# Performance work log

Measured on AMD Instinct MI355X. Metric: run time of the kernel, lower is better.

## Reference

```python
"""Hybrid YOCO-style autoregressive decoder trunk (DEPTH layers, all mixers causal).

Layers 0 .. DEPTH//2-1 (mixer A): gated short convolution y = W_out(B * conv3(C * (W_in x))).
Layers DEPTH//2 .. DEPTH-1 (mixer B): native sparse attention with compressed-block,
selected-block (top-n, gathered) and sliding-window branches, merged by sigmoid gates.
All key/value-side quantities of mixer B (three K/V pairs, compressed block keys/values)
are computed ONCE from the residual stream after the last mixer-A layer and shared by
every mixer-B layer; each B layer owns its query / gate projection and output projection.
Every layer: half-step SwiGLU FFN, token mixer, half-step SwiGLU FFN (macaron); every
sub-layer is wrapped in sandwich RMSNorm and adaLN shift/scale/gate from c.
Positions: ALiBi linear penalties (no rotation) in all attention branches.

Inputs: x (BATCH, SEQ, D_MODEL), c (BATCH, D_MODEL), weights from setup_inputs().
Output: (BATCH, SEQ, D_MODEL).
"""
import jax
import jax.numpy as jnp
from jax import lax

D_MODEL = 1024
BATCH = 8
SEQ = 4096
DEPTH = 4

N_HEADS = 16
HEAD_DIM = D_MODEL // N_HEADS
N_KV_GROUPS = 4
HEADS_PER_GROUP = N_HEADS // N_KV_GROUPS
N_BRANCH = 3
CMP_LEN = 32
CMP_STRIDE = 16
CMP_HIDDEN = 4 * HEAD_DIM
SLC_LEN = 64
SLC_TOP_N = 16
WINDOW = 512
Q_BLOCK = 64
D_FF = 2816
CONV_WIDTH = 3
RMS_EPS = 1e-6
NEG_INF = -1e30
FORCE_SCORE = 1e30


def rms_norm(x, g):
    x32 = x.astype(jnp.float32)
    y = x32 * lax.rsqrt(jnp.mean(x32 * x32, axis=-1, keepdims=True) + RMS_EPS)
    return (y * g.astype(jnp.float32)).astype(x.dtype)


def masked_softmax(s, mask):
    s = jnp.where(mask, s, NEG_INF)
    m = jnp.max(s, axis=-1, keepdims=True)
    e = jnp.where(mask, jnp.exp(s - m), 0.0)
    return e / jnp.maximum(jnp.sum(e, axis=-1, keepdims=True), 1e-30)


def alibi_slopes():
    h = jnp.arange(1, N_HEADS + 1, dtype=jnp.float32)
    return jnp.exp2(-8.0 * h / N_HEADS).reshape(N_KV_GROUPS, HEADS_PER_GROUP)


def modulate_pre(x, g_pre, shift, scale):
    return rms_norm(x, g_pre) * (1.0 + scale[:, None, :]) + shift[:, None, :]


def gated_post_add(x, y, g_post, gate, weight):
    return x + weight * gate[:, None, :] * rms_norm(y, g_post)


def swiglu_ffn(h, w_in, w_out):
    g, u = jnp.split(h @ w_in, 2, axis=-1)
    return (jax.nn.silu(g) * u) @ w_out


def causal_shift(v, n):
    if n == 0:
        return v
    return jnp.pad(v[:, :-n], ((0, 0), (n, 0), (0, 0)))


def short_conv_mixer(h, w_in, conv_w, w_out):
    b_gate, c_gate, u = jnp.split(h @ w_in, 3, axis=-1)
    v = c_gate * u
    y = sum(conv_w[k] * causal_shift(v, CONV_WIDTH - 1 - k) for k in range(CONV_WIDTH))
    return (b_gate * y) @ w_out


def build_shared_kv(x, c, kv_norm_g, kv_ada_w, kv_ada_b, kv_w, cmp_pos, cmp_w1, cmp_w2):
    '''K/V side of every NSA branch, computed once from the residual stream x.'''
    B, S, _ = x.shape
    G, dh = N_KV_GROUPS, HEAD_DIM
    shift, scale = jnp.split(jax.nn.silu(c) @ kv_ada_w + kv_ada_b, 2, axis=-1)
    h = modulate_pre(x, kv_norm_g, shift, scale)
    kv = (h @ kv_w).reshape(B, S, N_BRANCH, 2, G, dh)
    kv = jnp.transpose(kv, (2, 3, 0, 4, 1, 5))
    n_cmp = (S - CMP_LEN) // CMP_STRIDE + 1
    tok = jnp.arange(n_cmp)[:, None] * CMP_STRIDE + jnp.arange(CMP_LEN)[None, :]
    blocks = kv[0][:, :, :, tok] + cmp_pos[:, None, None, None]
    blocks = blocks.reshape(2, B, G, n_cmp, CMP_LEN * dh)
    hid = jax.nn.gelu(jnp.einsum('kbgnf,kfh->kbgnh', blocks, cmp_w1))
    kv_cmp = jnp.einsum('kbgnh,khd->kbgnd', hid, cmp_w2)
    kv_slc = kv[1].reshape(2, B, G, S // SLC_LEN, SLC_LEN, dh)
    kv_win = jnp.pad(kv[2], ((0, 0), (0, 0), (0, 0), (WINDOW, 0), (0, 0)))
    return kv_cmp, kv_slc, kv_win


def nsa_mixer(h, kv_cmp, kv_slc, kv_win, w_in, w_out):
    B, S, _ = h.shape
    G, R, dh = N_KV_GROUPS, HEADS_PER_GROUP, HEAD_DIM
    f32 = jnp.float32
    proj = h @ w_in
    q = proj[..., :N_HEADS * dh].reshape(B, S, G, R, dh) * (dh ** -0.5)
    gates = jax.nn.sigmoid(proj[..., N_HEADS * dh:].astype(f32)).reshape(B, S, N_BRANCH, G, R)
    k_cmp, v_cmp = kv_cmp[0], kv_cmp[1]
    k_slc, v_slc = kv_slc[0], kv_slc[1]
    k_win, v_win = kv_win[0], kv_win[1]
    n_cmp = k_cmp.shape[2]
    n_slc = k_slc.shape[2]
    top_n = min(SLC_TOP_N, n_slc)
    cmp_start = jnp.arange(n_cmp) * CMP_STRIDE
    cmp_end = cmp_start + CMP_LEN - 1
    slc_start = jnp.arange(n_slc) * SLC_LEN
    overlap = ((cmp_start[:, None] < slc_start[None, :] + SLC_LEN)
               & (cmp_end[:, None] >= slc_start[None, :])).astype(f32)
    slopes = alibi_slopes()
    sl5 = slopes[None, :, :, None, None]
    bi = jnp.arange(B)[:, None, None, None]
    gi = jnp.arange(G)[None, :, None, None]
    blk = jnp.arange(n_slc)

    def attend_block(qi):
        q0 = qi * Q_BLOCK
        qb = lax.dynamic_slice_in_dim(q, q0, Q_BLOCK, axis=1)
        t = q0 + jnp.arange(Q_BLOCK)
        d_cmp = t[:, None] - cmp_end[None, :]
        s = jnp.einsum('bqgrd,bgnd->bgrqn', qb, k_cmp, preferred_element_type=f32)
        s = s - sl5 * d_cmp.astype(f32)
        p_cmp = masked_softmax(s, d_cmp >= 0)
        o_cmp = jnp.einsum('bgrqn,bgnd->bqgrd', p_cmp.astype(v_cmp.dtype), v_cmp)
        imp = jnp.einsum('bgrqn,nj->bgqj', p_cmp, overlap)
        cur = t // SLC_LEN
        forced = (blk[None, :] == 0) | (blk[None, :] == cur[:, None]) | (blk[None, :] == cur[:, None] - 1)
        future = slc_start[None, :] > t[:, None]
        imp = jnp.where(forced, FORCE_SCORE, jnp.where(future, NEG_INF, imp))
        _, idx = lax.top_k(imp, top_n)
        k_sel = k_slc[bi, gi, idx]
        v_sel = v_slc[bi, gi, idx]
        d_sel = t[None, None, :, None, None] - (idx[..., None] * SLC_LEN + jnp.arange(SLC_LEN))
        s = jnp.einsum('bqgrd,bgqnld->bgrqnl', qb, k_sel, preferred_element_type=f32)
        s = s - slopes[None, :, :, None, None, None] * d_sel[:, :, None].astype(f32)
        s = s.reshape(B, G, R, Q_BLOCK, top_n * SLC_LEN)
        m_sel = (d_sel >= 0)[:, :, None].reshape(B, G, 1, Q_BLOCK, top_n * SLC_LEN)
        p_sel = masked_softmax(s, m_sel).reshape(B, G, R, Q_BLOCK, top_n, SLC_LEN)
        o_sel = jnp.einsum('bgrqnl,bgqnld->bqgrd', p_sel.astype(v_sel.dtype), v_sel)
        kw = lax.dynamic_slice_in_dim(k_win, q0, WINDOW + Q_BLOCK, axis=2)
        vw = lax.dynamic_slice_in_dim(v_win, q0, WINDOW + Q_BLOCK, axis=2)
        spos = q0 - WINDOW + jnp.arange(WINDOW + Q_BLOCK)
        d_win = t[:, None] - spos[None, :]
        m_win = (d_win >= 0) & (d_win < WINDOW) & (spos[None, :] >= 0)
        s = jnp.einsum('bqgrd,bgkd->bgrqk', qb, kw, preferred_element_type=f32)
        s = s - sl5 * d_win.astype(f32)
        p_win = masked_softmax(s, m_win)
        o_win = jnp.einsum('bgrqk,bgkd->bqgrd', p_win.astype(vw.dtype), vw)
        g = lax.dynamic_slice_in_dim(gates, q0, Q_BLOCK, axis=1)
        o = (g[:, :, 0, :, :, None] * o_cmp.astype(f32)
             + g[:, :, 1, :, :, None] * o_sel.astype(f32)
             + g[:, :, 2, :, :, None] * o_win.astype(f32))
        return o.astype(h.dtype)

    o = lax.map(attend_block, jnp.arange(S // Q_BLOCK))
    o = jnp.moveaxis(o, 0, 1).reshape(B, S, N_HEADS * dh)
    return o @ w_out


def setup_inputs(seed: int = 0) -> dict:
    key = jax.random.key(seed)
    ks = jax.random.split(key, 20)
    f32 = jnp.float32
    D = D_MODEL
    n_a = DEPTH // 2
    n_b = DEPTH - n_a
    kv_cols = N_BRANCH * 2 * N_KV_GROUPS * HEAD_DIM

    def dense(k, shape, fan_in):
        return jax.random.normal(k, shape, f32) * fan_in ** -0.5

    def small(k, shape, s):
        return jax.random.normal(k, shape, f32) * s

    return {
        "x": jax.random.normal(ks[0], (BATCH, SEQ, D), f32),
        "c": jax.random.normal(ks[1], (BATCH, D), f32),
        "ada_w": dense(ks[2], (DEPTH, D, 9 * D), D),
        "ada_b": small(ks[3], (DEPTH, 9 * D), 0.01),
        "norm_g": 1.0 + small(ks[4], (DEPTH, 3, 2, D), 0.05),
        "ffn_w_in": dense(ks[5], (DEPTH, 2, D, 2 * D_FF), D),
        "ffn_w_out": dense(ks[6], (DEPTH, 2, D_FF, D), D_FF),
        "a_w_in": dense(ks[7], (n_a, D, 3 * D), D),
        "a_conv": dense(ks[8], (n_a, CONV_WIDTH, D), CONV_WIDTH),
        "a_w_out": dense(ks[9], (n_a, D, D), D),
        "kv_norm_g": 1.0 + small(ks[10], (D,), 0.05),
        "kv_ada_w": dense(ks[11], (D, 2 * D), D),
        "kv_ada_b": small(ks[12], (2 * D,), 0.01),
        "kv_w": dense(ks[13], (D, kv_cols), D),
        "cmp_pos": small(ks[14], (2, CMP_LEN, HEAD_DIM), 0.1),
        "cmp_w1": dense(ks[15], (2, CMP_LEN * HEAD_DIM, CMP_HIDDEN), CMP_LEN * HEAD_DIM),
        "cmp_w2": dense(ks[16], (2, CMP_HIDDEN, HEAD_DIM), CMP_HIDDEN),
        "b_w_in": dense(ks[17], (n_b, D, N_HEADS * HEAD_DIM + N_BRANCH * N_HEADS), D),
        "b_w_out": dense(ks[18], (n_b, N_HEADS * HEAD_DIM, D), N_HEADS * HEAD_DIM),
    }


def reference(x, c, ada_w, ada_b, norm_g, ffn_w_in, ffn_w_out, a_w_in, a_conv, a_w_out,
              kv_norm_g, kv_ada_w, kv_ada_b, kv_w, cmp_pos, cmp_w1, cmp_w2, b_w_in, b_w_out):
    B = x.shape[0]
    D = x.shape[-1]
    n_a = DEPTH // 2
    kv_cmp = kv_slc = kv_win = None
    for layer in range(DEPTH):
        if layer == n_a:
            kv_cmp, kv_slc, kv_win = build_shared_kv(
                x, c, kv_norm_g, kv_ada_w, kv_ada_b, kv_w, cmp_pos, cmp_w1, cmp_w2)
        mod = (jax.nn.silu(c) @ ada_w[layer] + ada_b[layer]).reshape(B, 3, 3, D)
        g = norm_g[layer]
        h = modulate_pre(x, g[0, 0], mod[:, 0, 0], mod[:, 0, 1])
        y = swiglu_ffn(h, ffn_w_in[layer, 0], ffn_w_out[layer, 0])
        x = gated_post_add(x, y, g[0, 1], mod[:, 0, 2], 0.5)
        h = modulate_pre(x, g[1, 0], mod[:, 1, 0], mod[:, 1, 1])
        if layer < n_a:
            y = short_conv_mixer(h, a_w_in[layer], a_conv[layer], a_w_out[layer])
        else:
            y = nsa_mixer(h, kv_cmp, kv_slc, kv_win, b_w_in[layer - n_a], b_w_out[layer - n_a])
        x = gated_post_add(x, y, g[1, 1], mod[:, 1, 2], 1.0)
        h = modulate_pre(x, g[2, 0], mod[:, 2, 0], mod[:, 2, 1])
        y = swiglu_ffn(h, ffn_w_in[layer, 1], ffn_w_out[layer, 1])
        x = gated_post_add(x, y, g[2, 1], mod[:, 2, 2], 0.5)
    return x
```

## Files before the change

kernel.hip:

```cpp
#include <hip/hip_runtime.h>
#include <hip/hip_cooperative_groups.h>
#include <cstdio>
#include <cstdint>
namespace cg = cooperative_groups;
namespace pg8 {
#define PG8_LAS __attribute__((address_space(3)))
typedef unsigned short bf16_t;
typedef short bf16x8 __attribute__((ext_vector_type(8)));
typedef float f32x4 __attribute__((ext_vector_type(4)));
typedef unsigned u32x4 __attribute__((ext_vector_type(4)));
constexpr int BM = 256, BK = 64, HALF = 128, HTB = HALF * BK * 2  , STAGE_BYTES = 8 * HTB, NXCD = 8, WGM = 8;

__host__ __device__ __forceinline__ int lds_byte(int r, int c) { const int st = (r >> 4) * 2 + (c >> 5), rr = r & 15, cc = c & 31, ob = rr * 64 + cc * 2; return st * 1024 + (ob ^ (((ob >> 9) & 1) << 5)); }
__host__ __device__ __forceinline__ void stage_rc(int b, int& R, int& C) { const int st = b / 1024, sb = b % 1024, swz = sb ^ (((sb >> 9) & 1) << 5); R = (st >> 1) * 16 + swz / 64; C = (st & 1) * 32 + (swz % 64) / 2; }
__host__ __device__ __forceinline__ int perm32(int rho) { const int n = rho >> 4, i = rho & 15; return 8 * (i >> 2) + 4 * n + (i & 3); }

struct Unit { int pm, pn; };
struct Gemm { const bf16_t* A; const bf16_t* Bt; int M, N, K, lda; };

struct StaticOrder {
    int nM, nN, nwg, G, c;
    __host__ __device__ void init(int M, int N, int G_, int c_) { nM = M / BM; nN = N / BM; nwg = nM * nN; G = G_; c = c_; }
    __host__ __device__ bool next(int i, Unit& u) const {
        const long L = (long)i * G + c; if (L >= nwg) return false;
// ... 275 lines not shown
                for (int ai = 0; ai < 2; ++ai)
#pragma unroll
                    for (int m = 0; m < 4; ++m) {
                        float* gp = G + (size_t)(row0 + ai * HALF + m * 16) * 48 + col0;
#pragma unroll
                        for (int n = 0; n < 2; ++n) { f32x4 s;
#pragma unroll
                            for (int e = 0; e < 4; ++e) s[e] = frcp(1.f + fexp2(-acc[ai][0][m][n][e] * LOG2E));
                            *(f32x4*)(gp + 4 * n) = s; }
                    }
            }
        }
    }
};
struct EpiKV {
    static constexpr bool PERM = true, AFTER_DRAIN = false;
    bf16_t *KC, *KS, *KW, *VSt, *VWt;
    __device__ __forceinline__ void operator()(const f32x4 (&acc)[2][2][4][2], const Unit& u, int wr, int wc, int fr, int fq) const {
        const int br = u.pn >> 1, kv = u.pn & 1;
        const int row0 = u.pm * BM + wr * 64 + fr, b = row0 >> 12;
        const int d0 = (wc & 1) * 32 + 8 * fq;
        if (br == 0 || kv == 0) {
            bf16_t* base = br == 0 ? KC + (size_t)kv * 32 * 4096 * 64 : (br == 1 ? KS : KW);
#pragma unroll
            for (int ai = 0; ai < 2; ++ai)
#pragma unroll
                for (int m = 0; m < 4; ++m)
#pragma unroll
                    for (int bj = 0; bj < 2; ++bj) {
                        const int s = (row0 + ai * HALF + m * 16) & 4095, g = 2 * bj + (wc >> 1);
                        *(u32x4*)(base + ((size_t)(b * 4 + g) * 4096 + s) * 64 + d0) = pack8(acc[ai][bj][m][0], acc[ai][bj][m][1]);
                    }
        } else {
            bf16_t* base = br == 1 ? VSt : VWt;
#pragma unroll
            for (int ai = 0; ai < 2; ++ai)
#pragma unroll
                for (int m = 0; m < 4; ++m)
#pragma unroll
                    for (int bj = 0; bj < 2; ++bj) {
                        const int s = (row0 + ai * HALF + m * 16) & 4095, g = 2 * bj + (wc >> 1);
                        bf16_t* p = base + (((size_t)(b * 4 + g) * 64 + (s >> 6)) * 64 + d0) * 64 + (s & 63);
                        const u32x4 w = pack8(acc[ai][bj][m][0], acc[ai][bj][m][1]);
                        p[0 * 64] = (bf16_t)(w.x & 0xffffu); p[1 * 64] = (bf16_t)(w.x >> 16); p[2 * 64] = (bf16_t)(w.y & 0xffffu); p[3 * 64] = (bf16_t)(w.y >> 16);
                        p[4 * 64] = (bf16_t)(w.z & 0xffffu); p[5 * 64] = (bf16_t)(w.z >> 16); p[6 * 64] = (bf16_t)(w.w & 0xffffu); p[7 * 64] = (bf16_t)(w.w >> 16);
                    }
        }
    }
};
struct EpiCmp1 {
    static constexpr bool PERM = true, AFTER_DRAIN = false;
    bf16_t* O; const float* cbias;
    __device__ __forceinline__ void operator()(const f32x4 (&acc)[2][2][4][2], const Unit& u, int wr, int wc, int fr, int fq) const {
        const int row0 = u.pm * BM + wr * 64 + fr, col0 = wc * 32 + 8 * fq;
#pragma unroll
        for (int bj = 0; bj < 2; ++bj) {
            const f32x4 b0 = *(const f32x4*)(cbias + u.pn * 256 + col0 + bj * HALF), b1 = *(const f32x4*)(cbias + u.pn * 256 + col0 + bj * HALF + 4);
#pragma unroll
            for (int ai = 0; ai < 2; ++ai)
#pragma unroll
                for (int m = 0; m < 4; ++m) {
                    f32x4 x0 = acc[ai][bj][m][0] + b0, x1 = acc[ai][bj][m][1] + b1;
#pragma unroll
                    for (int e = 0; e < 4; ++e) {
                        { const float x = x0[e], z = 1.5957691216f * (x + 0.044715f * x * x * x); x0[e] = x * frcp(1.f + fexp2(-z * LOG2E)); }
                        { const float x = x1[e], z = 1.5957691216f * (x + 0.044715f * x * x * x); x1[e] = x * frcp(1.f + fexp2(-z * LOG2E)); }
                    }
                    *(u32x4*)(O + (size_t)(row0 + ai * HALF + m * 16) * 256 + col0 + bj * HALF) = pack8(x0, x1);
                }
        }
    }
};
struct DiagOrder {
    int G, c;
    __device__ bool next(int i, Unit& u) const { const int L = i * G + c; if (L >= 64) return false; u.pm = L; u.pn = L >> 5; return true; }
    __device__ __forceinline__ void a_ready(const Unit&) const {}
    __device__ __forceinline__ void done(const Unit&) const {}
};
}
struct Ctx { LAS unsigned char* lds; int tid, lane, wave, G, bid; };

__device__ __forceinline__ void conv_item(const float* W, int ldw, int ncv, int src_col0, int K, bf16_t* WT, int dst_row0, int kb, LAS float* scr, int lane) {
    const int k0 = 64 * kb, col = src_col0 + (lane & 31); const bool ok = col < ncv;
#pragma unroll 8
    for (int i = 0; i < 32; ++i) { const int kk = 2 * i + (lane >> 5); scr[kk * 33 + (lane & 31)] = ok ? W[(size_t)(k0 + kk) * ldw + col] : 0.f; }
    LDS_WAIT(); asm volatile("" ::: "memory");
    const int c = lane & 7;
#pragma unroll
    for (int j = 0; j < 4; ++j) { const int n = (lane >> 3) + 8 * j; const LAS float* s = scr + (8 * c) * 33 + n;
        u32x4 o; o.x = cvt_pk_bf16(s[0 * 33], s[1 * 33]); o.y = cvt_pk_bf16(s[2 * 33], s[3 * 33]); o.z = cvt_pk_bf16(s[4 * 33], s[5 * 33]); o.w = cvt_pk_bf16(s[6 * 33], s[7 * 33]);
        *(u32x4*)(WT + (size_t)(dst_row0 + n) * K + k0 + 8 * c) = o; }
    LDS_WAIT(); asm volatile("" ::: "memory");
}
#define PIN(k) uptr(LP->in[k])
__device__ __forceinline__ void p0_phase(const Ctx& X, const LAS Params* LP) {
    unsigned char* ws = uptr(LP->ws);
    LAS float* sc = (LAS float*)X.lds;
    LAS float* red = (LAS float*)(X.lds + 32768);
    for (int i = X.tid; i < 8192; i += 512) { const int b = i >> 10, k = i & 1023; sc[k * 8 + b] = silu_f(PIN(I_C)[i]); }
    __syncthreads();
    for (int it = X.bid; it < 608; it += X.G) {
        const float* W; const float* bias; float* out; int N, cb;
        if (it < 576) { const int l = it / 144; cb = it % 144; N = 9216; W = PIN(I_ADAW) + (size_t)l * 1024 * 9216; bias = PIN(I_ADAB) + l * 9216; out = (float*)(ws + WS_MOD) + (size_t)l * 8 * 9216; }
        else { cb = it - 576; N = 2048; W = PIN(I_KVADAW); bias = PIN(I_KVADAB); out = (float*)(ws + WS_KVMOD); }
        float a[8];
#pragma unroll
        for (int b = 0; b < 8; ++b) a[b] = 0.f;
        const float* wp = W + (size_t)(128 * X.wave) * N + 64 * cb + X.lane;
#pragma unroll 4
        for (int k = 0; k < 128; ++k) { const float w = wp[(size_t)k * N]; const f32x4 s0 = *(const LAS f32x4*)(sc + (128 * X.wave + k) * 8), s1 = *(const LAS f32x4*)(sc + (128 * X.wave + k) * 8 + 4);
            a[0] += s0[0] * w; a[1] += s0[1] * w; a[2] += s0[2] * w; a[3] += s0[3] * w; a[4] += s1[0] * w; a[5] += s1[1] * w; a[6] += s1[2] * w; a[7] += s1[3] * w; }
#pragma unroll
        for (int b = 0; b < 8; ++b) red[(X.wave * 8 + b) * 64 + X.lane] = a[b];
        __syncthreads();
        { const int b = X.tid >> 6, col = X.tid & 63; float s = bias[64 * cb + col];
#pragma unroll
          for (int w = 0; w < 8; ++w) s += red[(w * 8 + b) * 64 + col];
          out[(size_t)b * N + 64 * cb + col] = s; }
        __syncthreads();
    }
    for (int kv = 0; kv < 2; ++kv) if (X.bid == X.G - 1 - kv) {
        const int col = X.tid & 255, half = X.tid >> 8; const float* pos = PIN(I_CPOS) + kv * 2048 + half * 1024; const float* w1 = PIN(I_CW1) + ((size_t)kv * 2048 + half * 1024) * 256 + col;
        float s = 0.f;
        for (int f = 0; f < 1024; ++f) s += pos[f] * w1[(size_t)f * 256];
        red[X.tid] = s; __syncthreads();
        if (X.tid < 256) ((float*)(ws + WS_CBIAS))[kv * 256 + X.tid] = red[X.tid] + red[X.tid + 256];
        __syncthreads();
    }
    __syncthreads();
    LAS float* scr = (LAS float*)(X.lds + X.wave * 8448);
    const int gw = X.bid * 8 + X.wave, NGW = X.G * 8;
    for (int it = gw; it < 41472; it += NGW) {
        int r = it;
        if (r < 22528) { const int id = r / 2816, q = r % 2816, nb = q >> 4, kb = q & 15, pn = nb >> 3, jb = nb & 7;
            conv_item(PIN(I_FIN) + (size_t)id * 1024 * 5632, 5632, 5632, (jb >> 2) * 2816 + 128 * pn + 32 * (jb & 3), 1024, (bf16_t*)(ws + WS_FIN) + (size_t)id * 5632 * 1024, 32 * nb, kb, scr, X.lane); continue; } r -= 22528;
        if (r < 11264) { const int id = r / 1408, q = r % 1408, nb = q / 44, kb = q % 44;
            conv_item(PIN(I_FOUT) + (size_t)id * 2816 * 1024, 1024, 1024, 32 * nb, 2816, (bf16_t*)(ws + WS_FOUT) + (size_t)id * 1024 * 2816, 32 * nb, kb, scr, X.lane); continue; } r -= 11264;
        if (r < 3072) { const int id = r / 1536, q = r % 1536, nb = q >> 4, kb = q & 15, pn = nb >> 3, jb = nb & 7;
            const int src = pn < 8 ? ((jb >> 2) ? 2048 : 1024) + 128 * pn + 32 * (jb & 3) : 256 * (pn - 8) + 32 * jb;
            conv_item(PIN(I_AIN) + (size_t)id * 1024 * 3072, 3072, 3072, src, 1024, (bf16_t*)(ws + WS_AIN) + (size_t)id * 3072 * 1024, 32 * nb, kb, scr, X.lane); continue; } r -= 3072;
        if (r < 1024) { const int id = r / 512, q = r % 512, nb = q >> 4, kb = q & 15;
            conv_item(PIN(I_AOUT) + (size_t)id * 1024 * 1024, 1024, 1024, 32 * nb, 1024, (bf16_t*)(ws + WS_AOUT) + (size_t)id * 1024 * 1024, 32 * nb, kb, scr, X.lane); continue; } r -= 1024;
        if (r < 768) { const int nb = r >> 4, kb = r & 15;
            conv_item(PIN(I_KVW), 1536, 1536, 32 * nb, 1024, (bf16_t*)(ws + WS_KVW), 32 * nb, kb, scr, X.lane); continue; } r -= 768;
        if (r < 512) { const int id = r / 256, q = r % 256, nb = q >> 5, kb = q & 31;
            conv_item(PIN(I_CW1) + (size_t)id * 2048 * 256, 256, 256, 32 * nb, 2048, (bf16_t*)(ws + WS_CW1) + (size_t)id * 256 * 2048, 32 * nb, kb, scr, X.lane); continue; } r -= 512;
        if (r < 1280) { const int id = r / 640, q = r % 640, nb = q >> 4, kb = q & 15;
            conv_item(PIN(I_BIN) + (size_t)id * 1024 * 1072, 1072, 1072, 32 * nb, 1024, (bf16_t*)(ws + WS_BIN) + (size_t)id * 1280 * 1024, 32 * nb, kb, scr, X.lane); continue; } r -= 1280;
        { const int id = r / 512, q = r % 512, nb = q >> 4, kb = q & 15;
            conv_item(PIN(I_BOUT) + (size_t)id * 1024 * 1024, 1024, 1024, 32 * nb, 1024, (bf16_t*)(ws + WS_BOUT) + (size_t)id * 1024 * 1024, 32 * nb, kb, scr, X.lane); }
    }
}

struct UpdArgs { const float* xin; float* xout; const bf16_t* y; const float* part; const float* gate; const float* gpost; float w; int bstride;
                 const float* gpre; const float* shift; const float* scale; bf16_t* h; const float* gpre2; const float* shift2; const float* scale2; bf16_t* h2; };
__device__ __forceinline__ void update_phase(const Ctx& X, const UpdArgs& A) {
    constexpr int R = 2;
    const int gw = X.bid * 8 + X.wave, NGW = X.G * 8, c0 = 4 * X.lane;
    for (int row0 = gw; row0 < T; row0 += R * NGW) {
        f32x4 xv[R][4]; u32x2 yy[R][4]; f32x4 pp[R][4];
#pragma unroll
        for (int q = 0; q < R; ++q) { const int row = min(row0 + q * NGW, T - 1);
#pragma unroll
            for (int j = 0; j < 4; ++j) xv[q][j] = *(const f32x4*)(A.xin + (size_t)row * D + c0 + 256 * j);
            if (A.y) {
#pragma unroll
                for (int j = 0; j < 4; ++j) { yy[q][j] = *(const u32x2*)(A.y + (size_t)row * D + c0 + 256 * j); pp[q][j] = *(const f32x4*)(A.part + (size_t)row * 16 + 4 * j); }
            }
        }
#pragma unroll
        for (int q = 0; q < R; ++q) { const int row = row0 + q * NGW; if (row < T) {
            const int b = row >> 12;
            if (A.y) {
                const float ssq = ((pp[q][0][0] + pp[q][0][1]) + (pp[q][0][2] + pp[q][0][3])) + ((pp[q][1][0] + pp[q][1][1]) + (pp[q][1][2] + pp[q][1][3])) + ((pp[q][2][0] + pp[q][2][1]) + (pp[q][2][2] + pp[q][2][3])) + ((pp[q][3][0] + pp[q][3][1]) + (pp[q][3][2] + pp[q][3][3]));
                const float rs = A.w * __builtin_amdgcn_rsqf(ssq * (1.f / D) + EPS);
#pragma unroll
                for (int j = 0; j < 4; ++j) { const int c = c0 + 256 * j;
                    const f32x4 gt = *(const f32x4*)(A.gate + (size_t)b * A.bstride + c), gp = *(const f32x4*)(A.gpost + c);
                    const f32x4 yv = {__uint_as_float(yy[q][j].x << 16), __uint_as_float(yy[q][j].x & 0xffff0000u), __uint_as_float(yy[q][j].y << 16), __uint_as_float(yy[q][j].y & 0xffff0000u)};
                    xv[q][j] = xv[q][j] + gt * gp * yv * rs; }
            }
            if (A.xout) {
#pragma unroll
                for (int j = 0; j < 4; ++j) *(f32x4*)(A.xout + (size_t)row * D + c0 + 256 * j) = xv[q][j];
            }
            if (A.h) {
                float s = 0.f;
#pragma unroll
                for (int j = 0; j < 4; ++j) s += (xv[q][j][0] * xv[q][j][0] + xv[q][j][1] * xv[q][j][1]) + (xv[q][j][2] * xv[q][j][2] + xv[q][j][3] * xv[q][j][3]);
                const float r = __builtin_amdgcn_rsqf(wave_sum(s) * (1.f / D) + EPS);
#pragma unroll
                for (int j = 0; j < 4; ++j) { const int c = c0 + 256 * j;
                    const f32x4 g = *(const f32x4*)(A.gpre + c), sh = *(const f32x4*)(A.shift + (size_t)b * A.bstride + c), scl = *(const f32x4*)(A.scale + (size_t)b * A.bstride + c);
                    const f32x4 hv = xv[q][j] * r * g * (scl + 1.f) + sh; u32x2 o; o.x = cvt_pk_bf16(hv[0], hv[1]); o.y = cvt_pk_bf16(hv[2], hv[3]);
                    *(u32x2*)(A.h + (size_t)row * D + c) = o; }
                if (A.h2) {
#pragma unroll
                    for (int j = 0; j < 4; ++j) { const int c = c0 + 256 * j;
                        const f32x4 g = *(const f32x4*)(A.gpre2 + c), sh = *(const f32x4*)(A.shift2 + (size_t)b * 2048 + c), scl = *(const f32x4*)(A.scale2 + (size_t)b * 2048 + c);
                        const f32x4 hv = xv[q][j] * r * g * (scl + 1.f) + sh; u32x2 o; o.x = cvt_pk_bf16(hv[0], hv[1]); o.y = cvt_pk_bf16(hv[2], hv[3]);
                        *(u32x2*)(A.h2 + (size_t)row * D + c) = o; }
                }
            }
        } }
    }
}

__device__ __forceinline__ void unpack8(const u32x4 w, float (&f)[8]) {
    f[0] = __uint_as_float(w.x << 16); f[1] = __uint_as_float(w.x & 0xffff0000u); f[2] = __uint_as_float(w.y << 16); f[3] = __uint_as_float(w.y & 0xffff0000u);
    f[4] = __uint_as_float(w.z << 16); f[5] = __uint_as_float(w.z & 0xffff0000u); f[6] = __uint_as_float(w.w << 16); f[7] = __uint_as_float(w.w & 0xffff0000u);
}
__device__ __forceinline__ void conv_phase(const Ctx& X, const bf16_t* V, const bf16_t* Bg, const float* cw, bf16_t* Z) {
    const int gt = X.bid * 512 + X.tid, NT = X.G * 512;
    for (int i = gt; i < T * 128; i += NT) {
        const int row = i >> 7, c = (i & 127) * 8, s = row & 4095;
        const u32x4 z0 = {0u, 0u, 0u, 0u};
        const u32x4 v2 = *(const u32x4*)(V + (size_t)row * D + c), v1 = s >= 1 ? *(const u32x4*)(V + (size_t)(row - 1) * D + c) : z0, v0 = s >= 2 ? *(const u32x4*)(V + (size_t)(row - 2) * D + c) : z0;
        const u32x4 bb = *(const u32x4*)(Bg + (size_t)row * D + c);
        float a0[8], a1[8], a2[8], bf[8], o[8]; unpack8(v0, a0); unpack8(v1, a1); unpack8(v2, a2); unpack8(bb, bf);
#pragma unroll
        for (int e = 0; e < 8; ++e) o[e] = bf[e] * (cw[c + e] * a0[e] + cw[D + c + e] * a1[e] + cw[2 * D + c + e] * a2[e]);
        u32x4 w; w.x = cvt_pk_bf16(o[0], o[1]); w.y = cvt_pk_bf16(o[2], o[3]); w.z = cvt_pk_bf16(o[4], o[5]); w.w = cvt_pk_bf16(o[6], o[7]);
        *(u32x4*)(Z + (size_t)row * D + c) = w;
    }
}

__device__ __forceinline__ void cmp2_phase(const Ctx& X, const bf16_t* hidc, const float* w2, bf16_t* kcmp, bf16_t* vcmpT) {
    const int gt = X.bid * 512 + X.tid, NT = X.G * 512;
    for (int i = gt; i < 16384 * 16; i += NT) {
        const int row = i >> 4, c = (i & 15) * 4, kv = row >> 13, rr = row & 8191;
        const float* w = w2 + (size_t)kv * 256 * 64 + c; const bf16_t* hp = hidc + (size_t)row * 256;
        f32x4 a = {0.f, 0.f, 0.f, 0.f};
        for (int k = 0; k < 256; k += 8) { float hf[8]; unpack8(*(const u32x4*)(hp + k), hf);
// ... 272 lines not shown
        if (i * X.G >= 2048) break;
        if (k < 2048) { const int qt = 63 - (k >> 5), bg = k & 31; attn_item(X, A, bg >> 2, bg & 3, qt, mode); }
    }
    RING_DRAIN_BAR();
}
#define XB_TMO      128
#define XB_XCNT(j)  (256  + 64 * (j))
#define XB_XSUB(j)  (1280 + 64 * (j))
#define XB_XGEN(j)  (2304 + 64 * (j))
#define XB_TOP      3328
#define XB_TOPGEN   3392
#define XCD_BAR_WORDS 3456
#define XB_SPIN_CAP (1u << 18)

__device__ __forceinline__ unsigned xb_ld(unsigned* p)              { return __hip_atomic_load(p, __ATOMIC_RELAXED, __HIP_MEMORY_SCOPE_AGENT); }
__device__ __forceinline__ unsigned xb_add(unsigned* p, unsigned v) { return __hip_atomic_fetch_add(p, v, __ATOMIC_RELAXED, __HIP_MEMORY_SCOPE_AGENT); }
__device__ __forceinline__ unsigned xb_xcc_id() { return (unsigned)__builtin_amdgcn_s_getreg((3 << 11) | 20) & 0xFu; }
#define XB_SPIN(cond, bar) do { unsigned _sp = 0; while (cond) { __builtin_amdgcn_s_sleep(1); \
    if ((++_sp & 255u) == 0u) { if (xb_ld(&(bar)[XB_TMO])) break; if (_sp > XB_SPIN_CAP) { atomicAdd(&(bar)[XB_TMO], 1u); break; } } } } while (0)

struct XcdBarrier {
    unsigned* bar; unsigned x;
    volatile LAS unsigned* st;
};

__device__ __forceinline__ XcdBarrier xcd_barrier_post(unsigned* bar, volatile LAS unsigned* st) {
    XcdBarrier b; b.bar = bar; b.x = xb_xcc_id(); b.st = st;
    if (threadIdx.x == 0) (void)xb_add(&bar[XB_XCNT(b.x)], 1u);
    return b;
}
__device__ __forceinline__ void xcd_barrier_complete(unsigned* bar, unsigned x, unsigned& nloc, unsigned& nx) {
    const unsigned G = gridDim.x * gridDim.y * gridDim.z;
    unsigned sum, cnt, mine, sp = 0u;
    for (;;) {
        sum = 0u; cnt = 0u; mine = 0u;
#pragma unroll
        for (unsigned j = 0; j < 16; ++j) { const unsigned c = xb_ld(&bar[XB_XCNT(j)]); sum += c; cnt += (c > 0u) ? 1u : 0u; mine = (j == x) ? c : mine; }
        if (sum == G) break;
        __builtin_amdgcn_s_sleep(1);
        if ((++sp & 255u) == 0u) { if (xb_ld(&bar[XB_TMO])) break; if (sp > XB_SPIN_CAP) { atomicAdd(&bar[XB_TMO], 1u); break; } }
    }
    nloc = mine > 0u ? mine : 1u; nx = cnt > 0u ? cnt : 1u;
}

__device__ __forceinline__ void xcd_barrier(const XcdBarrier& b) {
    asm volatile("s_waitcnt vmcnt(0)" ::: "memory");
    __syncthreads();
    if (threadIdx.x == 0) {
        unsigned* bar = b.bar;
        __builtin_amdgcn_s_waitcnt(0);
        unsigned nloc = b.st[0], nx = b.st[1];
        if (nloc == 0u) { xcd_barrier_complete(bar, b.x, nloc, nx); b.st[0] = nloc; b.st[1] = nx; }
        const unsigned old = xb_add(&bar[XB_XSUB(b.x)], 1u);
        const unsigned gen = old / nloc;
        if (old + 1u == (gen + 1u) * nloc) {
            __builtin_amdgcn_fence(__ATOMIC_RELEASE, "agent");
            asm volatile("s_waitcnt vmcnt(0)" ::: "memory");
            const unsigned og = xb_add(&bar[XB_TOP], 1u);
            const unsigned tg = og / nx;
            if (og + 1u == (tg + 1u) * nx) xb_add(&bar[XB_TOPGEN], 1u);
            else XB_SPIN(xb_ld(&bar[XB_TOPGEN]) == tg, bar);
            __builtin_amdgcn_fence(__ATOMIC_ACQUIRE, "agent");
            xb_add(&bar[XB_XGEN(b.x)], 1u);
            asm volatile("s_waitcnt vmcnt(0)" ::: "memory");
        } else {
            XB_SPIN(xb_ld(&bar[XB_XGEN(b.x)]) == gen, bar);
            __builtin_amdgcn_fence(__ATOMIC_ACQUIRE, "agent");
            asm volatile("s_waitcnt vmcnt(0)" ::: "memory");
        }
    }
    __syncthreads();
}

__global__ void __launch_bounds__(512, 2) yoco_fwd(Params Pk) {
    extern __shared__ __attribute__((aligned(16))) unsigned char lds_raw[];
    cg::grid_group grid = cg::this_grid();
    { LAS Params* LP = (LAS Params*)((LAS unsigned char*)lds_raw); if (threadIdx.x == 0) {
#pragma unroll
        for (int i = 0; i < 19; ++i) LP->in[i] = Pk.in[i];
        LP->out = Pk.out; LP->ws = Pk.ws; LP->ph_lo = Pk.ph_lo; LP->ph_hi = Pk.ph_hi; } }
    volatile LAS unsigned* xb_st = (volatile LAS unsigned*)((LAS unsigned char*)lds_raw + 192);
    if (threadIdx.x == 0) { xb_st[0] = 0u; xb_st[1] = 0u; }
    unsigned* const xb_words = (unsigned*)(Pk.ws + WS_BAR);
    if (blockIdx.x == 0) { for (int i = threadIdx.x; i < XCD_BAR_WORDS; i += 512) __hip_atomic_store(xb_words + i, 0u, __ATOMIC_RELAXED, __HIP_MEMORY_SCOPE_AGENT); }
    asm volatile("s_waitcnt vmcnt(0)" ::: "memory");
    __syncthreads();
    const int ph_lo = Pk.ph_lo, ph_hi = Pk.ph_hi;
    grid.sync();
    (void)xcd_barrier_post(xb_words, xb_st);
    {
        int tid_ = threadIdx.x, g_ = gridDim.x, b_ = blockIdx.x; asm volatile("" : "+v"(tid_), "+s"(g_), "+s"(b_));
        Ctx X; X.lds = (LAS unsigned char*)lds_raw + 256; X.tid = tid_; X.lane = X.tid & 63; X.wave = __builtin_amdgcn_readfirstlane(X.tid >> 6); X.G = g_; X.bid = b_;
        p0_phase(X, (const LAS Params*)(X.lds - 256)); __syncthreads();
        XcdBarrier xbar; xbar.bar = xb_words; xbar.x = xb_xcc_id(); xbar.st = xb_st; xcd_barrier(xbar);
    }
    int dupflag_ = 0; (void)dupflag_;
    for (int ph = ph_lo < 1 ? 1 : ph_lo; ph < ph_hi; ++ph) {
        int cur_st_ = -1; (void)cur_st_;
        asm volatile("" ::: "memory");
        int tid_ = threadIdx.x, g_ = gridDim.x, b_ = blockIdx.x; asm volatile("" : "+v"(tid_), "+s"(g_), "+s"(b_));
        Ctx X; X.lds = (LAS unsigned char*)lds_raw + 256; X.tid = tid_; X.lane = X.tid & 63; X.wave = __builtin_amdgcn_readfirstlane(X.tid >> 6); X.G = g_; X.bid = b_;
        Params P;
        { const LAS Params* LP = (const LAS Params*)(X.lds - 256);
          P.in[I_X] = uptr(LP->in[I_X]); P.in[I_NORMG] = uptr(LP->in[I_NORMG]); P.in[I_ACONV] = uptr(LP->in[I_ACONV]); P.in[I_KVNG] = uptr(LP->in[I_KVNG]); P.in[I_CW2] = uptr(LP->in[I_CW2]);
          P.out = uptr(LP->out); P.ws = uptr(LP->ws); }
        unsigned char* ws = P.ws;
        bf16_t* const H = (bf16_t*)(ws + WS_H); bf16_t* const HID = (bf16_t*)(ws + WS_HID); bf16_t* const HID2 = (bf16_t*)(ws + WS_HID + 64 * MiB); bf16_t* const Y = (bf16_t*)(ws + WS_Y);
        float* const PART = (float*)(ws + WS_PART); float* const GATES = (float*)(ws + WS_GATES);
        const float* const MOD = (const float*)(ws + WS_MOD); const float* const KVMOD = (const float*)(ws + WS_KVMOD);
        const float* const NG = P.in[I_NORMG];
        if (ph == 1) {
            UpdArgs U{}; U.xin = P.in[I_X]; U.xout = P.out; U.bstride = 9216; U.gpre = NG; U.shift = MOD; U.scale = MOD + 1024; U.h = H;

#ifndef SKIP_UPD
update_phase(X, U);
#endif

        } else {
            int p = ph - 2, l, st;
            if (p < 20) { l = p / 10; st = p % 10; } else if (p < 23) { l = 2; st = 10 + (p - 20); } else { p -= 23; l = 2 + p / 10; st = p % 10; }
            cur_st_ = st;
            const float* modl = MOD + (size_t)l * 8 * 9216; const float* ngl = NG + (size_t)l * 6 * 1024;
            if (st == 0 || st == 7) {
                const int s = st == 0 ? 0 : 1;
                pg8::Gemm g{H, (const bf16_t*)(ws + WS_FIN) + (size_t)(l * 2 + s) * 5632 * 1024, T, 5632, 1024, 1024}; pg8::StaticOrder S; S.init(T, 5632, X.G, X.bid);
                pg8::EpiSwiglu E{HID};

#ifndef REP_G1
#define REP_G1 1
#endif
for (int rep_ = 0; rep_ < REP_G1; ++rep_) pg8::gemm_phase<pg8::EpiSwiglu, pg8::StaticOrder, true, true>(X.lds, g, S, E, X.tid);

            } else if (st == 1 || st == 8 || st == 5) {
                pg8::Gemm g;
                if (st == 5) { g = pg8::Gemm{l < 2 ? H : HID2, l < 2 ? (const bf16_t*)(ws + WS_AOUT) + (size_t)l * 1024 * 1024 : (const bf16_t*)(ws + WS_BOUT) + (size_t)(l - 2) * 1024 * 1024, T, 1024, 1024, 1024}; }
                else { g = pg8::Gemm{HID, (const bf16_t*)(ws + WS_FOUT) + (size_t)(l * 2 + (st == 8 ? 1 : 0)) * 1024 * 2816, T, 1024, 2816, 2816}; }
                pg8::StaticOrder S; S.init(T, 1024, X.G, X.bid);
                pg8::EpiY E{Y, PART};

pg8::gemm_phase<pg8::EpiY, pg8::StaticOrder, true, true>(X.lds, g, S, E, X.tid);

            } else if (st == 2 || st == 6 || st == 9) {
                const int sub = st == 2 ? 0 : (st == 6 ? 1 : 2);
                UpdArgs U{}; U.xin = P.out; U.xout = P.out; U.y = Y; U.part = PART; U.gate = modl + (sub * 3 + 2) * 1024; U.gpost = ngl + (sub * 2 + 1) * 1024; U.w = sub == 1 ? 1.0f : 0.5f; U.bstride = 9216;
                if (sub < 2) { U.gpre = ngl + ((sub + 1) * 2) * 1024; U.shift = modl + ((sub + 1) * 3) * 1024; U.scale = modl + ((sub + 1) * 3 + 1) * 1024; U.h = H; }
                else if (l < 3) { U.gpre = ngl + 6 * 1024; U.shift = modl + 8 * 9216; U.scale = modl + 8 * 9216 + 1024; U.h = H;
                    if (l == 1) { U.gpre2 = P.in[I_KVNG]; U.shift2 = KVMOD; U.scale2 = KVMOD + 1024; U.h2 = HID; } }

#ifndef SKIP_UPD
update_phase(X, U);
#endif

            } else if (st == 3) {
                if (l < 2) {
                    pg8::Gemm g{H, (const bf16_t*)(ws + WS_AIN) + (size_t)l * 3072 * 1024, T, 3072, 1024, 1024}; pg8::StaticOrder S; S.init(T, 3072, X.G, X.bid);
                    pg8::EpiConvIn E{HID, HID2};

#ifndef SKIP_G3
pg8::gemm_phase<pg8::EpiConvIn, pg8::StaticOrder, true, true>(X.lds, g, S, E, X.tid);
#endif

                } else {
                    pg8::Gemm g{H, (const bf16_t*)(ws + WS_BIN) + (size_t)(l - 2) * 1280 * 1024, T, 1280, 1024, 1024}; pg8::StaticOrder S; S.init(T, 1280, X.G, X.bid);
                    pg8::EpiQG E{HID, GATES};

#ifndef SKIP_G3B
pg8::gemm_phase<pg8::EpiQG, pg8::StaticOrder, true, true>(X.lds, g, S, E, X.tid);
// ... 75 lines not shown
```

Measured before the change: 7.790 ms.

## Vectorize weight prologue GEMV, batch conversion loads, add dynamic work counter

The setup phase that computes adaLN modulation vectors now has each lane handle four columns with f32x4 loads, so each block covers 256 columns and there are a quarter as many work items. The weight-transpose conversion loads all 32 values into registers before writing them to LDS, which lets more global loads be in flight at once. The conversion items are now handed out through an atomic counter in chunks of eight instead of a static stride, to balance load across waves. The counter sits past the XCD barrier words, so the zeroing range is extended to cover it. This adds register pressure and relies on that counter slot not overlapping other workspace data.

```diff
diff --git a/kernel.hip b/kernel.hip
--- a/kernel.hip
+++ b/kernel.hip
@@ -381,8 +381,11 @@
 
 __device__ __forceinline__ void conv_item(const float* W, int ldw, int ncv, int src_col0, int K, bf16_t* WT, int dst_row0, int kb, LAS float* scr, int lane) {
     const int k0 = 64 * kb, col = src_col0 + (lane & 31); const bool ok = col < ncv;
-#pragma unroll 8
-    for (int i = 0; i < 32; ++i) { const int kk = 2 * i + (lane >> 5); scr[kk * 33 + (lane & 31)] = ok ? W[(size_t)(k0 + kk) * ldw + col] : 0.f; }
+    float wv[32];
+#pragma unroll
+    for (int i = 0; i < 32; ++i) { const int kk = 2 * i + (lane >> 5); wv[i] = ok ? W[(size_t)(k0 + kk) * ldw + col] : 0.f; }
+#pragma unroll
+    for (int i = 0; i < 32; ++i) { const int kk = 2 * i + (lane >> 5); scr[kk * 33 + (lane & 31)] = wv[i]; }
     LDS_WAIT(); asm volatile("" ::: "memory");
     const int c = lane & 7;
 #pragma unroll
@@ -398,24 +401,31 @@
     LAS float* red = (LAS float*)(X.lds + 32768);
     for (int i = X.tid; i < 8192; i += 512) { const int b = i >> 10, k = i & 1023; sc[k * 8 + b] = silu_f(PIN(I_C)[i]); }
     __syncthreads();
-    for (int it = X.bid; it < 608; it += X.G) {
+    for (int it = X.bid; it < 152; it += X.G) {
         const float* W; const float* bias; float* out; int N, cb;
-        if (it < 576) { const int l = it / 144; cb = it % 144; N = 9216; W = PIN(I_ADAW) + (size_t)l * 1024 * 9216; bias = PIN(I_ADAB) + l * 9216; out = (float*)(ws + WS_MOD) + (size_t)l * 8 * 9216; }
-        else { cb = it - 576; N = 2048; W = PIN(I_KVADAW); bias = PIN(I_KVADAB); out = (float*)(ws + WS_KVMOD); }
-        float a[8];
-#pragma unroll
-        for (int b = 0; b < 8; ++b) a[b] = 0.f;
-        const float* wp = W + (size_t)(128 * X.wave) * N + 64 * cb + X.lane;
-#pragma unroll 4
-        for (int k = 0; k < 128; ++k) { const float w = wp[(size_t)k * N]; const f32x4 s0 = *(const LAS f32x4*)(sc + (128 * X.wave + k) * 8), s1 = *(const LAS f32x4*)(sc + (128 * X.wave + k) * 8 + 4);
-            a[0] += s0[0] * w; a[1] += s0[1] * w; a[2] += s0[2] * w; a[3] += s0[3] * w; a[4] += s1[0] * w; a[5] += s1[1] * w; a[6] += s1[2] * w; a[7] += s1[3] * w; }
-#pragma unroll
-        for (int b = 0; b < 8; ++b) red[(X.wave * 8 + b) * 64 + X.lane] = a[b];
+        if (it < 144) { const int l = it / 36; cb = it % 36; N = 9216; W = PIN(I_ADAW) + (size_t)l * 1024 * 9216; bias = PIN(I_ADAB) + l * 9216; out = (float*)(ws + WS_MOD) + (size_t)l * 8 * 9216; }
+        else { cb = it - 144; N = 2048; W = PIN(I_KVADAW); bias = PIN(I_KVADAB); out = (float*)(ws + WS_KVMOD); }
+        f32x4 a[8];
+#pragma unroll
+        for (int b = 0; b < 8; ++b) a[b] = (f32x4){0.f, 0.f, 0.f, 0.f};
+        const float* wp = W + (size_t)(128 * X.wave) * N + 256 * cb + 4 * X.lane;
+#pragma unroll 1
+        for (int k0 = 0; k0 < 128; k0 += 8) {
+            f32x4 w[8];
+#pragma unroll
+            for (int k = 0; k < 8; ++k) w[k] = *(const f32x4*)(wp + (size_t)(k0 + k) * N);
+#pragma unroll
+            for (int k = 0; k < 8; ++k) { const f32x4 s0 = *(const LAS f32x4*)(sc + (128 * X.wave + k0 + k) * 8), s1 = *(const LAS f32x4*)(sc + (128 * X.wave + k0 + k) * 8 + 4);
+                a[0] += w[k] * s0[0]; a[1] += w[k] * s0[1]; a[2] += w[k] * s0[2]; a[3] += w[k] * s0[3]; a[4] += w[k] * s1[0]; a[5] += w[k] * s1[1]; a[6] += w[k] * s1[2]; a[7] += w[k] * s1[3]; }
+        }
+#pragma unroll
+        for (int b = 0; b < 8; ++b) *(LAS f32x4*)(red + ((X.wave * 8 + b) * 256 + 4 * X.lane)) = a[b];
         __syncthreads();
-        { const int b = X.tid >> 6, col = X.tid & 63; float s = bias[64 * cb + col];
-#pragma unroll
-          for (int w = 0; w < 8; ++w) s += red[(w * 8 + b) * 64 + col];
-          out[(size_t)b * N + 64 * cb + col] = s; }
+#pragma unroll
+        for (int r4 = 0; r4 < 4; ++r4) { const int o = X.tid + 512 * r4, b = o >> 8, col = o & 255; float s = bias[256 * cb + col];
+#pragma unroll
+            for (int w = 0; w < 8; ++w) s += red[(w * 8 + b) * 256 + col];
+            out[(size_t)b * N + 256 * cb + col] = s; }
         __syncthreads();
     }
     for (int kv = 0; kv < 2; ++kv) if (X.bid == X.G - 1 - kv) {
@@ -428,8 +438,11 @@
     }
     __syncthreads();
     LAS float* scr = (LAS float*)(X.lds + X.wave * 8448);
-    const int gw = X.bid * 8 + X.wave, NGW = X.G * 8;
-    for (int it = gw; it < 41472; it += NGW) {
+    unsigned* const ctr = (unsigned*)(ws + WS_BAR) + 3520;
+    for (;;) {
+        unsigned base_ = 0u; if (X.lane == 0) base_ = __hip_atomic_fetch_add(ctr, 8u, __ATOMIC_RELAXED, __HIP_MEMORY_SCOPE_AGENT);
+        const int base = __builtin_amdgcn_readfirstlane((int)base_); if (base >= 41472) break;
+      for (int it = base; it < base + 8; ++it) {
         int r = it;
         if (r < 22528) { const int id = r / 2816, q = r % 2816, nb = q >> 4, kb = q & 15, pn = nb >> 3, jb = nb & 7;
             conv_item(PIN(I_FIN) + (size_t)id * 1024 * 5632, 5632, 5632, (jb >> 2) * 2816 + 128 * pn + 32 * (jb & 3), 1024, (bf16_t*)(ws + WS_FIN) + (size_t)id * 5632 * 1024, 32 * nb, kb, scr, X.lane); continue; } r -= 22528;
@@ -448,6 +461,7 @@
             conv_item(PIN(I_BIN) + (size_t)id * 1024 * 1072, 1072, 1072, 32 * nb, 1024, (bf16_t*)(ws + WS_BIN) + (size_t)id * 1280 * 1024, 32 * nb, kb, scr, X.lane); continue; } r -= 1280;
         { const int id = r / 512, q = r % 512, nb = q >> 4, kb = q & 15;
             conv_item(PIN(I_BOUT) + (size_t)id * 1024 * 1024, 1024, 1024, 32 * nb, 1024, (bf16_t*)(ws + WS_BOUT) + (size_t)id * 1024 * 1024, 32 * nb, kb, scr, X.lane); }
+      }
     }
 }
 
@@ -886,7 +900,7 @@
     volatile LAS unsigned* xb_st = (volatile LAS unsigned*)((LAS unsigned char*)lds_raw + 192);
     if (threadIdx.x == 0) { xb_st[0] = 0u; xb_st[1] = 0u; }
     unsigned* const xb_words = (unsigned*)(Pk.ws + WS_BAR);
-    if (blockIdx.x == 0) { for (int i = threadIdx.x; i < XCD_BAR_WORDS; i += 512) __hip_atomic_store(xb_words + i, 0u, __ATOMIC_RELAXED, __HIP_MEMORY_SCOPE_AGENT); }
+    if (blockIdx.x == 0) { for (int i = threadIdx.x; i < XCD_BAR_WORDS + 128; i += 512) __hip_atomic_store(xb_words + i, 0u, __ATOMIC_RELAXED, __HIP_MEMORY_SCOPE_AGENT); }
     asm volatile("s_waitcnt vmcnt(0)" ::: "memory");
     __syncthreads();
     const int ph_lo = Pk.ph_lo, ph_hi = Pk.ph_hi;
```

Measured after the change: 7.599 ms. 1.03x faster.
